# Optimization experiments

Hardware: AMD Instinct MI355X
Metric: run time of the kernel (lower is better)

## Reference

```python
import jax, jax.numpy as jnp
from jax import lax


D_MODEL = 1024
BATCH = 16
SEQ = 2048
DEPTH = 4
DEC_BATCH = 8
DEC_SEQ = 2048

HEAD_DIM = 64
HGRN_WIDTH = (3 * D_MODEL) // 8
HGRN_HEADS = HGRN_WIDTH // HEAD_DIM
RWKV_WIDTH = (3 * D_MODEL) // 8
RWKV_HEADS = RWKV_WIDTH // HEAD_DIM
CONV_WIDTH = D_MODEL - HGRN_WIDTH - RWKV_WIDTH
DECAY_LORA = 32
ICLR_LORA = 32
GATE_LORA = 64
CONV_KERNEL = 31
CONV_PAD = (CONV_KERNEL - 1) // 2
FFN_HIDDEN = 4 * D_MODEL
CHUNK = 32
LN_EPS = 1e-5
RMS_EPS = 1e-6
GN_EPS = 64e-5
DN_ALPHA = (2 * DEPTH) ** 0.25
DN_BETA = (8 * DEPTH) ** -0.25

N_HGRN_COLS = 5 * HGRN_WIDTH
N_RWKV_COLS = 3 * RWKV_WIDTH + 2 * DECAY_LORA + 2 * ICLR_LORA + GATE_LORA
N_CONV_COLS = 2 * CONV_WIDTH
N_IN = N_HGRN_COLS + N_RWKV_COLS + N_CONV_COLS
IN_SPLITS = (N_HGRN_COLS, N_HGRN_COLS + N_RWKV_COLS)
RWKV_SPLITS = (RWKV_WIDTH, 2 * RWKV_WIDTH, 3 * RWKV_WIDTH,
               3 * RWKV_WIDTH + 2 * DECAY_LORA,
               3 * RWKV_WIDTH + 2 * DECAY_LORA + 2 * ICLR_LORA)


def _layer_norm(x, g, b, eps=LN_EPS):
    xf = x.astype(jnp.float32)
    mu = jnp.mean(xf, -1, keepdims=True)
    var = jnp.mean(jnp.square(xf - mu), -1, keepdims=True)
    return ((xf - mu) * lax.rsqrt(var + eps) * g.astype(jnp.float32) + b.astype(jnp.float32)).astype(x.dtype)


def _fwd_bwd(t2):
    return jnp.stack([t2[0], jnp.flip(t2[1], axis=1)])


def _hgrn2_chunkwise(q, log_f, k, v):
    *lead, L, K = q.shape
    V = v.shape[-1]
    n = L // CHUNK
    def blk(t):
        return t.reshape(*lead, n, CHUNK, t.shape[-1])
    q, log_f, k, v = blk(q), blk(log_f), blk(k), blk(v)
    lam = jnp.cumsum(log_f, axis=-2)
    lam_end = lam[..., -1:, :]
    q_dec = q * jnp.exp(lam)
    k_inv = k * jnp.exp(-lam)
    k_end = k * jnp.exp(lam_end - lam)
    upto_t = jnp.tril(jnp.ones((CHUNK, CHUNK), dtype=bool))
    scores = jnp.where(upto_t, jnp.einsum('...tk,...sk->...ts', q_dec, k_inv), 0.0)
    o_intra = jnp.einsum('...ts,...sv->...tv', scores, v)
    d_state = jnp.einsum('...sk,...sv->...kv', k_end, v)
    block_decay = jnp.exp(lam_end[..., 0, :])

    def step(S, inp):
        dec, dS = inp
        return dec[..., None] * S + dS, S

    s0 = jnp.zeros((*lead, K, V), jnp.float32)
    _, s_in = lax.scan(step, s0, (jnp.moveaxis(block_decay, -2, 0), jnp.moveaxis(d_state, -3, 0)))
    s_in = jnp.moveaxis(s_in, 0, -3)
    o_inter = jnp.einsum('...tk,...kv->...tv', q_dec, s_in)
    return (o_intra + o_inter).reshape(*lead, L, V)


def _hgrn2_mixer(cols, lb, norm_g):
    B, L, _ = cols.shape
    q, f_fw, f_bw, inp, g = jnp.split(cols.astype(jnp.float32), 5, axis=-1)
    lb = lb.astype(jnp.float32)[:, None, None, :]
    f = lb + (1.0 - lb) * jax.nn.sigmoid(jnp.stack([f_fw, f_bw]))

    def heads(t2):
        t2 = _fwd_bwd(t2)
        return t2.reshape(2, B, L, HGRN_HEADS, HEAD_DIM).transpose(0, 1, 3, 2, 4)

    o = _hgrn2_chunkwise(heads(jnp.stack([q, q])), heads(jnp.log(f)), heads(1.0 - f),
                         heads(jnp.stack([inp, inp])))
    o = o[0] + jnp.flip(o[1], axis=2)
    o = o.transpose(0, 2, 1, 3)
    o = o * lax.rsqrt(jnp.mean(jnp.square(o), -1, keepdims=True) + RMS_EPS) \
        * norm_g.astype(jnp.float32).reshape(HGRN_HEADS, HEAD_DIM)
    return o.reshape(B, L, HGRN_WIDTH) * jax.nn.silu(g)


def _rwkv7_step(S, inp):
    r, decay, k, v, kk, a = inp
    sa = jnp.einsum('dbhvk,dbhk->dbhv', S, -kk)
    S = S * decay[..., None, :] + sa[..., None] * (kk * a)[..., None, :] + v[..., None] * k[..., None, :]
    o = jnp.einsum('dbhvk,dbhk->dbhv', S, r)
    return S, o


def _rwkv7_mixer(cols, shift_mu, w0, w_up, a0, a_up, g_up, k_k, k_a, r_k, gn_g, gn_b):
    B, L, _ = cols.shape
    H, K, W = RWKV_HEADS, HEAD_DIM, RWKV_WIDTH
    u = cols.astype(jnp.float32)
    u_prev = jnp.pad(u[:, :-1], ((0, 0), (1, 0), (0, 0)))
    u_next = jnp.pad(u[:, 1:], ((0, 0), (0, 1), (0, 0)))
    u = u + shift_mu[0] * (u_prev - u) + shift_mu[1] * (u_next - u)
    r, k, v, wd, ad, gd = jnp.split(u, list(RWKV_SPLITS), axis=-1)
    wd = jnp.tanh(wd).reshape(B, L, 2, DECAY_LORA)
    ad = ad.reshape(B, L, 2, ICLR_LORA)
    w = -jax.nn.softplus(-(w0[:, None, None, :] + jnp.einsum('bldr,drc->dblc', wd, w_up))) - 0.5
    decay = jnp.exp(-jnp.exp(w.astype(jnp.float32)))
    a = jax.nn.sigmoid((a0[:, None, None, :] + jnp.einsum('bldr,drc->dblc', ad, a_up)).astype(jnp.float32))
    g = jnp.einsum('blr,rc->blc', jax.nn.sigmoid(gd), g_up).astype(jnp.float32)
    kk = (k * k_k).reshape(B, L, H, K)
    kk = (kk / jnp.maximum(jnp.linalg.norm(kk, axis=-1, keepdims=True), 1e-12)).reshape(B, L, W)
    k_dir = (k * (1.0 + (a - 1.0) * k_a)).astype(jnp.float32)

    def seq(t2):
        t2 = _fwd_bwd(t2.astype(jnp.float32))
        return jnp.moveaxis(t2.reshape(2, B, L, H, K), 2, 0)

    def shared(t):
        return seq(jnp.stack([t, t]))

    s0 = jnp.zeros((2, B, H, K, K), jnp.float32)
    _, o = lax.scan(_rwkv7_step, s0, (shared(r), seq(decay), seq(k_dir), shared(v), shared(kk), seq(a)))
    o = jnp.moveaxis(o, 0, 2)
    o = o[0] + jnp.flip(o[1], axis=1)
    mu_o = jnp.mean(o, -1, keepdims=True)
    var_o = jnp.mean(jnp.square(o - mu_o), -1, keepdims=True)
    o = (o - mu_o) * lax.rsqrt(var_o + GN_EPS) * gn_g.reshape(H, K) + gn_b.reshape(H, K)
    rh = r.reshape(B, L, H, K)
    kh = (0.5 * (k_dir[0] + k_dir[1])).reshape(B, L, H, K)
    vh = v.reshape(B, L, H, K)
    bonus = jnp.sum(rh * kh * r_k, -1, keepdims=True) * vh
    return ((o + bonus).reshape(B, L, W) * g).astype(jnp.float32)


def _conv_mixer(cols, conv_w, conv_b, ln_g, ln_b):
    val, gate = jnp.split(cols, 2, axis=-1)
    z = val * jax.nn.sigmoid(gate)
    z = lax.conv_general_dilated(z, conv_w[:, None, :], window_strides=(1,),
                                 padding=[(CONV_PAD, CONV_PAD)],
                                 dimension_numbers=('NWC', 'WIO', 'NWC'),
                                 feature_group_count=CONV_WIDTH) + conv_b
    return jax.nn.silu(_layer_norm(z, ln_g, ln_b))


def _encode(x, ln_in_g, ln_in_b, hgrn_lb_logits, w_in, hgrn_norm_g, rwkv_shift_mu, rwkv_w0,
            rwkv_w_up, rwkv_a0, rwkv_a_up, rwkv_g_up, rwkv_k_k, rwkv_k_a, rwkv_r_k, rwkv_gn_g,
            rwkv_gn_b, conv_w, conv_b, conv_ln_g, conv_ln_b, w_out, ln1_g, ln1_b, w_ffn_up,
            w_ffn_down, ln2_g, ln2_b):
    x = _layer_norm(x, ln_in_g, ln_in_b)
    lb_all = jnp.cumsum(jax.nn.softmax(hgrn_lb_logits.astype(jnp.float32), axis=1), axis=1)[:, :DEPTH]
    for l in range(DEPTH):
        proj = jnp.einsum('bld,dn->bln', x, w_in[l])
        h_cols, r_cols, c_cols = jnp.split(proj, list(IN_SPLITS), axis=-1)
        y_h = _hgrn2_mixer(h_cols, lb_all[:, l], hgrn_norm_g[l]).astype(x.dtype)
        y_r = _rwkv7_mixer(r_cols, rwkv_shift_mu[l], rwkv_w0[l], rwkv_w_up[l], rwkv_a0[l],
                           rwkv_a_up[l], rwkv_g_up[l], rwkv_k_k[l], rwkv_k_a[l], rwkv_r_k[l],
                           rwkv_gn_g[l], rwkv_gn_b[l]).astype(x.dtype)
        y_c = _conv_mixer(c_cols, conv_w[l], conv_b[l], conv_ln_g[l], conv_ln_b[l]).astype(x.dtype)
        mix = jnp.concatenate([y_h, y_r, y_c], axis=-1)
        x = _layer_norm(DN_ALPHA * x + jnp.einsum('bld,de->ble', mix, w_out[l]), ln1_g[l], ln1_b[l])
        hid = jnp.square(jax.nn.relu(jnp.einsum('bld,df->blf', x, w_ffn_up[l])))
        x = _layer_norm(DN_ALPHA * x + jnp.einsum('blf,fd->bld', hid, w_ffn_down[l]), ln2_g[l], ln2_b[l])
    return x


def setup_inputs(seed: int = 0) -> dict:
    key = jax.random.key(seed)
    ks = jax.random.split(key, 32)
    f32 = jnp.float32
    D, W, R, C = D_MODEL, HGRN_WIDTH, RWKV_WIDTH, CONV_WIDTH

    def nrm(k, shape, scale):
        return scale * jax.random.normal(k, shape, f32)

    return {
        'x_prompt': nrm(ks[0], (BATCH, SEQ, D), 1.0),
        'x_sample': nrm(ks[1], (DEC_BATCH, DEC_SEQ, D), 1.0),
        'ln_in_g': 1.0 + nrm(ks[2], (D,), 0.02),
        'ln_in_b': nrm(ks[3], (D,), 0.02),
        'hgrn_lb_logits': nrm(ks[4], (2, DEPTH + 1, W), 0.1),
        'w_in': nrm(ks[5], (DEPTH, D, N_IN), D ** -0.5),
        'hgrn_norm_g': 1.0 + nrm(ks[6], (DEPTH, W), 0.02),
        'rwkv_shift_mu': jax.random.uniform(ks[7], (DEPTH, 2, N_RWKV_COLS), f32, 0.0, 0.5),
        'rwkv_w0': jax.random.uniform(ks[8], (DEPTH, 2, R), f32, -3.0, 1.0),
        'rwkv_w_up': nrm(ks[9], (DEPTH, 2, DECAY_LORA, R), 0.1 * DECAY_LORA ** -0.5),
        'rwkv_a0': nrm(ks[10], (DEPTH, 2, R), 0.5),
        'rwkv_a_up': nrm(ks[11], (DEPTH, 2, ICLR_LORA, R), 0.1 * ICLR_LORA ** -0.5),
        'rwkv_g_up': nrm(ks[12], (DEPTH, GATE_LORA, R), GATE_LORA ** -0.5),
        'rwkv_k_k': 0.85 + nrm(ks[13], (DEPTH, R), 0.05),
        'rwkv_k_a': 1.0 + nrm(ks[14], (DEPTH, R), 0.05),
        'rwkv_r_k': nrm(ks[15], (DEPTH, RWKV_HEADS, HEAD_DIM), 0.1),
        'rwkv_gn_g': 1.0 + nrm(ks[16], (DEPTH, R), 0.02),
        'rwkv_gn_b': nrm(ks[17], (DEPTH, R), 0.02),
        'conv_w': nrm(ks[18], (DEPTH, CONV_KERNEL, C), CONV_KERNEL ** -0.5),
        'conv_b': nrm(ks[19], (DEPTH, C), 0.02),
        'conv_ln_g': 1.0 + nrm(ks[20], (DEPTH, C), 0.02),
        'conv_ln_b': nrm(ks[21], (DEPTH, C), 0.02),
        'w_out': nrm(ks[22], (DEPTH, D, D), DN_BETA * D ** -0.5),
        'ln1_g': 1.0 + nrm(ks[23], (DEPTH, D), 0.02),
        'ln1_b': nrm(ks[24], (DEPTH, D), 0.02),
        'w_ffn_up': nrm(ks[25], (DEPTH, D, FFN_HIDDEN), DN_BETA * D ** -0.5),
        'w_ffn_down': nrm(ks[26], (DEPTH, FFN_HIDDEN, D), DN_BETA * FFN_HIDDEN ** -0.5),
        'ln2_g': 1.0 + nrm(ks[27], (DEPTH, D), 0.02),
        'ln2_b': nrm(ks[28], (DEPTH, D), 0.02),
    }


def reference(x_prompt, x_sample, ln_in_g, ln_in_b, hgrn_lb_logits, w_in, hgrn_norm_g, rwkv_shift_mu,
              rwkv_w0, rwkv_w_up, rwkv_a0, rwkv_a_up, rwkv_g_up, rwkv_k_k, rwkv_k_a, rwkv_r_k,
              rwkv_gn_g, rwkv_gn_b, conv_w, conv_b, conv_ln_g, conv_ln_b, w_out, ln1_g, ln1_b,
# ... rest of the reference not shown
```

## Files before the change

### kernel.hip

```cpp
#include <hip/hip_runtime.h>
#include <hip/hip_cooperative_groups.h>
#include <cstdio>
#include <cstdint>
namespace cg = cooperative_groups;

#define LAS __attribute__((address_space(3)))
typedef unsigned short bf16_t;
typedef short bf16x8 __attribute__((ext_vector_type(8)));
typedef float f32x4 __attribute__((ext_vector_type(4)));
typedef unsigned u32x4 __attribute__((ext_vector_type(4)));
typedef unsigned u32x2 __attribute__((ext_vector_type(2)));

constexpr int D = 1024, SEQL = 2048, NSEQ = 24, MROWS = NSEQ * SEQL, DEPTH = 4, FFN = 4096;
constexpr int NIN = 3776, NINP = 3840, PS = 4096;
constexpr int RW = 384, NRW = 1344;
constexpr int P_YC = 0, P_Q = 256, P_I = 640, P_FF = 1024, P_FB = 1408, P_G = 1792;
constexpr int P_RW = 2176, P_R = P_RW, P_K = P_RW + 384, P_V = P_RW + 768, P_WD = P_RW + 1152, P_AD = P_RW + 1216, P_GD = P_RW + 1280;
constexpr int P_CV = 3520, P_CG = 3776;
constexpr float LN_EPS = 1e-5f, RMS_EPS = 1e-6f, GN_EPS = 64e-5f;
constexpr float DN_ALPHA = 1.681792830507429f;

constexpr size_t OFF_WIN = 0, SZ_WIN = (size_t)NINP * D * 2;
constexpr size_t OFF_WOUT = OFF_WIN + SZ_WIN, SZ_WOUT = (size_t)D * D * 2;
constexpr size_t OFF_WUP = OFF_WOUT + SZ_WOUT, SZ_WUP = (size_t)FFN * D * 2;
// ... 46 lines not shown
#define XB_TOP      3328
#define XB_TOPGEN   3392
#define XCD_BAR_WORDS 3456
#define XB_SPIN_CAP (1u << 22)
__device__ __forceinline__ unsigned xb_ld(unsigned* p)              { return __hip_atomic_load(p, __ATOMIC_RELAXED, __HIP_MEMORY_SCOPE_AGENT); }
__device__ __forceinline__ unsigned xb_add(unsigned* p, unsigned v) { return __hip_atomic_fetch_add(p, v, __ATOMIC_RELAXED, __HIP_MEMORY_SCOPE_AGENT); }
__device__ __forceinline__ unsigned xb_xcc_id() { return (unsigned)__builtin_amdgcn_s_getreg((3 << 11) | 20) & 0xFu; }
#define XB_SPIN(cond, bar) do { unsigned _sp = 0; while (cond) { __builtin_amdgcn_s_sleep(1); \
    if ((++_sp & 255u) == 0u) { if (xb_ld(&(bar)[XB_TMO])) break; if (_sp > XB_SPIN_CAP) { atomicAdd(&(bar)[XB_TMO], 1u); break; } } } } while (0)
struct XcdBarrier { unsigned* bar; unsigned x; volatile LAS unsigned* st; };
__device__ __forceinline__ XcdBarrier xcd_barrier_post(unsigned* bar, volatile LAS unsigned* st) {
    XcdBarrier b; b.bar = bar; b.x = xb_xcc_id(); b.st = st;
    if (threadIdx.x == 0) (void)xb_add(&bar[XB_XCNT(b.x)], 1u);
    return b;
}
__device__ __forceinline__ void xcd_barrier_complete(unsigned* bar, unsigned x, unsigned& nloc, unsigned& nx) {
    const unsigned G = gridDim.x * gridDim.y * gridDim.z;
    unsigned sum, cnt, mine, sp = 0u;
    for (;;) {
        sum = 0u; cnt = 0u; mine = 0u;
#pragma unroll
        for (unsigned j = 0; j < 16; ++j) { const unsigned c = xb_ld(&bar[XB_XCNT(j)]); sum += c; cnt += (c > 0u) ? 1u : 0u; mine = (j == x) ? c : mine; }
        if (sum == G) break;
        __builtin_amdgcn_s_sleep(1);
        if ((++sp & 255u) == 0u) { if (xb_ld(&bar[XB_TMO])) break; if (sp > XB_SPIN_CAP) { atomicAdd(&bar[XB_TMO], 1u); break; } }
    }
    nloc = mine > 0u ? mine : 1u; nx = cnt > 0u ? cnt : 1u;
}
__device__ __forceinline__ void xcd_barrier(const XcdBarrier& b) {
    asm volatile("s_waitcnt vmcnt(0)" ::: "memory");
    __syncthreads();
    if (threadIdx.x == 0) {
        unsigned* bar = b.bar;
        __builtin_amdgcn_s_waitcnt(0);
        unsigned nloc = b.st[0], nx = b.st[1];
        if (nloc == 0u) { xcd_barrier_complete(bar, b.x, nloc, nx); b.st[0] = nloc; b.st[1] = nx; }
        const unsigned old = xb_add(&bar[XB_XSUB(b.x)], 1u);
        const unsigned gen = old / nloc;
        if (old + 1u == (gen + 1u) * nloc) {
            __builtin_amdgcn_fence(__ATOMIC_RELEASE, "agent");
            asm volatile("s_waitcnt vmcnt(0)" ::: "memory");
            const unsigned og = xb_add(&bar[XB_TOP], 1u);
            const unsigned tg = og / nx;
            if (og + 1u == (tg + 1u) * nx) xb_add(&bar[XB_TOPGEN], 1u);
            else XB_SPIN(xb_ld(&bar[XB_TOPGEN]) == tg, bar);
            __builtin_amdgcn_fence(__ATOMIC_ACQUIRE, "agent");
            xb_add(&bar[XB_XGEN(b.x)], 1u);
            asm volatile("s_waitcnt vmcnt(0)" ::: "memory");
        } else {
            XB_SPIN(xb_ld(&bar[XB_XGEN(b.x)]) == gen, bar);
            __builtin_amdgcn_fence(__ATOMIC_ACQUIRE, "agent");
            asm volatile("s_waitcnt vmcnt(0)" ::: "memory");
        }
    }
    __syncthreads();
}

namespace pg8 {
constexpr int BM = 256, BK = 64, HALF = 128, HTB = HALF * BK * 2, STAGE_BYTES = 8 * HTB, NXCD = 8, WGM = 8;
__device__ __forceinline__ int lds_byte(int r, int c) { const int st = (r >> 4) * 2 + (c >> 5), rr = r & 15, cc = c & 31, ob = rr * 64 + cc * 2; return st * 1024 + (ob ^ (((ob >> 9) & 1) << 5)); }
__device__ __forceinline__ void stage_rc(int b, int& R, int& C) { const int st = b / 1024, sb = b % 1024, swz = sb ^ (((sb >> 9) & 1) << 5); R = (st >> 1) * 16 + swz / 64; C = (st & 1) * 32 + (swz % 64) / 2; }
__device__ __forceinline__ int perm32(int rho) { const int n = rho >> 4, i = rho & 15; return 8 * (i >> 2) + 4 * n + (i & 3); }
struct Unit { int pm, pn; };
struct Gemm { const bf16_t* A; const bf16_t* Bt; int M, N, K, lda; };
struct StaticOrder {
    int nM, nN, nwg, G, c;
    __device__ void init(int M, int N, int G_, int c_) { nM = M / BM; nN = N / BM; nwg = nM * nN; G = G_; c = c_; }
    __device__ bool next(int i, Unit& u) const {
        const long L = (long)i * G + c; if (L >= nwg) return false;
        int wgid = (int)L; { const int q = nwg / NXCD, r = nwg % NXCD, xcd = wgid % NXCD, off = wgid / NXCD; wgid = (xcd < r ? xcd * (q + 1) : r * (q + 1) + (xcd - r) * q) + off; }
        const int nig = WGM * nN, gid = wgid / nig, fm = gid * WGM, gsz = (nM - fm) < WGM ? (nM - fm) : WGM;
        u.pm = fm + ((wgid % nig) % gsz); u.pn = (wgid % nig) / gsz; return true;
    }
};
__device__ __forceinline__ unsigned cvt_pk_bf16(float lo, float hi) { unsigned r; asm volatile("v_cvt_pk_bf16_f32 %0, %1, %2" : "=v"(r) : "v"(lo), "v"(hi)); return r; }

template <int ACT  > struct EpiBf16 {
    static constexpr bool PERM = true;
    bf16_t* O; int ldc;
    __device__ __forceinline__ void operator()(const f32x4 (&acc)[2][2][4][2], const Unit& u, int wr, int wc, int fr, int fq) const {
        const int row0 = u.pm * BM + wr * 64 + fr; const int col0 = u.pn * BM + wc * 32 + 8 * fq;
#pragma unroll
        for (int ai = 0; ai < 2; ++ai)
#pragma unroll
            for (int m = 0; m < 4; ++m) { bf16_t* rowp = O + (size_t)(row0 + ai * HALF + m * 16) * ldc + col0;
#pragma unroll
                for (int bj = 0; bj < 2; ++bj) { f32x4 v0 = acc[ai][bj][m][0], v1 = acc[ai][bj][m][1];
                    if (ACT == 1) {
#pragma unroll
                        for (int j = 0; j < 4; ++j) { float a = fmaxf(v0[j], 0.f), b = fmaxf(v1[j], 0.f); v0[j] = a * a; v1[j] = b * b; } }
                    u32x4 w; w.x = cvt_pk_bf16(v0[0], v0[1]); w.y = cvt_pk_bf16(v0[2], v0[3]); w.z = cvt_pk_bf16(v1[0], v1[1]); w.w = cvt_pk_bf16(v1[2], v1[3]);
                    *(u32x4*)(rowp + bj * HALF) = w; } }
    }
};
struct EpiResid {
    static constexpr bool PERM = false;
    float* C; int ldc; float alpha;
    __device__ __forceinline__ void operator()(const f32x4 (&acc)[2][2][4][2], const Unit& u, int wr, int wc, int fr, int fq) const {
        const int row0 = u.pm * BM + wr * 64 + fr, col0 = u.pn * BM + wc * 32 + 4 * fq;
#pragma unroll
        for (int ai = 0; ai < 2; ++ai)
#pragma unroll
            for (int m = 0; m < 4; ++m) { float* rowp = C + (size_t)(row0 + ai * HALF + m * 16) * ldc + col0;
                f32x4 old[2][2];
#pragma unroll
                for (int bj = 0; bj < 2; ++bj)
#pragma unroll
                    for (int n = 0; n < 2; ++n) old[bj][n] = *(const f32x4*)(rowp + bj * HALF + n * 16);
#pragma unroll
                for (int bj = 0; bj < 2; ++bj)
#pragma unroll
                    for (int n = 0; n < 2; ++n) *(f32x4*)(rowp + bj * HALF + n * 16) = old[bj][n] * alpha + acc[ai][bj][m][n]; }
    }
};

template <class Epi, class Sched>
__device__ __forceinline__ void gemm_phase(LAS unsigned char* lds, const Gemm g, const Sched& S, const Epi& E) {
    const int tid = opaque_tid(), wid = __builtin_amdgcn_readfirstlane(tid >> 6), lane = tid & 63, wr = wid >> 2, wc = wid & 3, fr = lane & 15, fq = lane >> 4;
    const int K = g.K, nt = K / BK, lda = g.lda;
    unsigned voffA[2], voffB[2];
#pragma unroll
    for (int i = 0; i < 2; ++i) { int R, C; stage_rc(tid * 16 + i * 8192, R, C); const int Rb = Epi::PERM ? ((R & ~31) + perm32(R & 31)) : R;
        voffA[i] = (unsigned)(R * lda + C) * 2u; voffB[i] = (unsigned)(Rb * K + C) * 2u; }
    const size_t kstep = (size_t)(BK * 2);
    const size_t hstepA = (size_t)HALF * lda * 2, hstepB = (size_t)HALF * K * 2;
    const size_t tstepA = 2 * hstepA, tstepB = 2 * hstepB;
    const unsigned ldsw = (unsigned)wid * 1024u;
    const int aoff = lds_byte(wr * 64 + fr, fq * 8), boff = lds_byte(wc * 32 + fr, fq * 8);
#define PG8_SA(b, h) (((b) * 2 + (h)) * HTB)
#define PG8_SB(b, h) ((4 + (b) * 2 + (h)) * HTB)
#define PG8_STAGE(bufoff, gbase, voff) do { _Pragma("unroll") for (int _i = 0; _i < 2; ++_i) \
        __builtin_amdgcn_global_load_lds((const unsigned*)((const char*)(gbase) + (voff)[_i]), (LAS unsigned*)(lds + (bufoff) + ldsw + _i * 8192), 16, 0, 0); } while (0)
#define PG8_LDA(dst, b, h) do { _Pragma("unroll") for (int m = 0; m < 4; ++m) _Pragma("unroll") for (int k = 0; k < 2; ++k) dst[m][k] = *(const LAS bf16x8*)(lds + PG8_SA(b, h) + aoff + m * 2048 + k * 1024); } while (0)
#define PG8_LDB(dst, b, h) do { _Pragma("unroll") for (int n = 0; n < 2; ++n) _Pragma("unroll") for (int k = 0; k < 2; ++k) dst[n][k] = *(const LAS bf16x8*)(lds + PG8_SB(b, h) + boff + n * 2048 + k * 1024); } while (0)
#define PG8_MMA(ai, bj, At, Bt) do { __builtin_amdgcn_s_setprio(1); _Pragma("unroll") for (int m = 0; m < 4; ++m) _Pragma("unroll") for (int n = 0; n < 2; ++n) _Pragma("unroll") for (int k = 0; k < 2; ++k) \
        acc[ai][bj][m][n] = __builtin_amdgcn_mfma_f32_16x16x32_bf16(Bt[n][k], At[m][k], acc[ai][bj][m][n], 0, 0, 0); __builtin_amdgcn_s_setprio(0); } while (0)
#define PG8_WAIT_V(n) asm volatile("s_waitcnt vmcnt(" #n ")" ::: "memory")
#define PG8_WAIT_L(n) asm volatile("s_waitcnt lgkmcnt(" #n ")" ::: "memory")
#define PG8_BAR __builtin_amdgcn_s_barrier()
#define PG8_SCHED __builtin_amdgcn_sched_barrier(0)
    Unit cur, nxt; int ui = 0;
    if (!S.next(0, cur)) return;
    f32x4 acc[2][2][4][2];
#pragma unroll
    for (int a = 0; a < 2; ++a)
#pragma unroll
        for (int b = 0; b < 2; ++b)
#pragma unroll
            for (int m = 0; m < 4; ++m)
#pragma unroll
                for (int n = 0; n < 2; ++n) acc[a][b][m][n] = (f32x4){0.f, 0.f, 0.f, 0.f};
    bf16x8 At[4][2], B0[2][2], B1[2][2];
    const char* cA = (const char*)g.A + (size_t)cur.pm * tstepA; const char* cB = (const char*)g.Bt + (size_t)cur.pn * tstepB;
    PG8_STAGE(PG8_SB(0, 0), cB, voffB); PG8_STAGE(PG8_SA(0, 0), cA, voffA); PG8_STAGE(PG8_SB(0, 1), cB + hstepB, voffB); PG8_STAGE(PG8_SA(0, 1), cA + hstepA, voffA);
    if (wr == 1) PG8_BAR;
    PG8_WAIT_V(4); PG8_BAR;
    PG8_STAGE(PG8_SB(1, 0), cB + kstep, voffB); PG8_STAGE(PG8_SA(1, 0), cA + kstep, voffA); PG8_STAGE(PG8_SB(1, 1), cB + hstepB + kstep, voffB);
    PG8_WAIT_V(6); PG8_BAR;
    for (;;) {
        const bool has_next = S.next(ui + 1, nxt);
        const char* nA = has_next ? (const char*)g.A + (size_t)nxt.pm * tstepA : cA; const char* nB = has_next ? (const char*)g.Bt + (size_t)nxt.pn * tstepB : cB;
        for (int t = 0; t < nt; t += 2) {
            const bool last = (t == nt - 2);
            const char* a1 = cA + (size_t)(t + 1) * kstep;
            const char* a2 = last ? nA : cA + (size_t)(t + 2) * kstep; const char* b2 = last ? nB : cB + (size_t)(t + 2) * kstep;
            const char* a3 = a2 + kstep; const char* b3 = b2 + kstep;
            PG8_LDB(B0, 0, 0); PG8_SCHED; PG8_LDA(At, 0, 0); PG8_STAGE(PG8_SA(1, 1), a1 + hstepA, voffA);
            PG8_WAIT_L(8); PG8_BAR; PG8_WAIT_L(0); PG8_MMA(0, 0, At, B0); PG8_BAR; PG8_SCHED;
            PG8_LDB(B1, 0, 1); PG8_STAGE(PG8_SB(0, 0), b2, voffB);
            PG8_BAR; PG8_WAIT_L(0); PG8_MMA(0, 1, At, B1); PG8_BAR;
            PG8_LDA(At, 0, 1); PG8_STAGE(PG8_SA(0, 0), a2, voffA);
            PG8_BAR; PG8_WAIT_L(0); PG8_MMA(1, 0, At, B0); PG8_BAR; PG8_SCHED;
            PG8_STAGE(PG8_SB(0, 1), b2 + hstepB, voffB);
            PG8_WAIT_V(6); PG8_BAR; PG8_MMA(1, 1, At, B1); PG8_BAR;
            PG8_LDB(B0, 1, 0); PG8_SCHED; PG8_LDA(At, 1, 0); PG8_STAGE(PG8_SA(0, 1), a2 + hstepA, voffA);
            PG8_WAIT_L(8); PG8_BAR; PG8_WAIT_L(0); PG8_MMA(0, 0, At, B0); PG8_BAR; PG8_SCHED;
            PG8_LDB(B1, 1, 1); PG8_STAGE(PG8_SB(1, 0), b3, voffB);
            PG8_BAR; PG8_WAIT_L(0); PG8_MMA(0, 1, At, B1); PG8_BAR;
            PG8_LDA(At, 1, 1); PG8_STAGE(PG8_SA(1, 0), a3, voffA);
            PG8_BAR; PG8_WAIT_L(0); PG8_MMA(1, 0, At, B0); PG8_BAR; PG8_SCHED;
            PG8_STAGE(PG8_SB(1, 1), b3 + hstepB, voffB);
            PG8_WAIT_V(6); PG8_BAR; PG8_MMA(1, 1, At, B1); PG8_BAR;
        }
        E(acc, cur, wr, wc, fr, fq);
        if (!has_next) break;
#pragma unroll
        for (int a = 0; a < 2; ++a)
#pragma unroll
            for (int b = 0; b < 2; ++b)
#pragma unroll
                for (int m = 0; m < 4; ++m)
#pragma unroll
                    for (int n = 0; n < 2; ++n) acc[a][b][m][n] = (f32x4){0.f, 0.f, 0.f, 0.f};
        cur = nxt; cA = nA; cB = nB; ++ui;
    }
    PG8_WAIT_V(0);
    if (wr == 0) PG8_BAR;
    PG8_BAR;
#undef PG8_SA
#undef PG8_SB
#undef PG8_STAGE
#undef PG8_LDA
#undef PG8_LDB
#undef PG8_MMA
#undef PG8_WAIT_V
#undef PG8_WAIT_L
#undef PG8_BAR
#undef PG8_SCHED
}
}

__device__ __forceinline__ void transpose_item(const float* W, int Nsrc, int ksrc0, int nsrc0, bf16_t* WT, int K, int k0, int n0, LAS float* scr, int lane) {
#pragma unroll 8
    for (int i = 0; i < 32; ++i) { const int kk = 2 * i + (lane >> 5);
        scr[kk * 33 + (lane & 31)] = nsrc0 >= 0 ? W[(size_t)(ksrc0 + kk) * Nsrc + nsrc0 + (lane & 31)] : 0.f; }
    asm volatile("s_waitcnt lgkmcnt(0)" ::: "memory");
    const int c = lane & 7;
#pragma unroll
    for (int j = 0; j < 4; ++j) { const int n = (lane >> 3) + 8 * j; const LAS float* s = scr + (8 * c) * 33 + n;
        u32x4 o; o.x = pk2(s[0 * 33], s[1 * 33]); o.y = pk2(s[2 * 33], s[3 * 33]); o.z = pk2(s[4 * 33], s[5 * 33]); o.w = pk2(s[6 * 33], s[7 * 33]);
        *(u32x4*)(WT + (size_t)(n0 + n) * K + k0 + 8 * c) = o; }
    asm volatile("s_waitcnt lgkmcnt(0)" ::: "memory");
}
__device__ __forceinline__ int win_colmap(int n0) {
    if (n0 < 384) return n0;
    if (n0 < 768) return 1152 + (n0 - 384);
    if (n0 < 1152) return 384 + (n0 - 768);
    if (n0 < 1536) return 768 + (n0 - 1152);
    if (n0 < NIN) return n0;
    return -1;
}
__device__ __forceinline__ void convert_weights(const Params& p, int l, LAS unsigned char* lds, int widx, int nw) {
    const int tid_ = opaque_tid(); const int wave = tid_ >> 6, lane = tid_ & 63;
    LAS float* scr = (LAS float*)(lds + wave * 8448);
    bf16_t* win_t = (bf16_t*)(p.ws + OFF_WIN); bf16_t* wout_t = (bf16_t*)(p.ws + OFF_WOUT); bf16_t* wup_t = (bf16_t*)(p.ws + OFF_WUP); bf16_t* wdn_t = (bf16_t*)(p.ws + OFF_WDN);
    const float* w_in = p.in[5] + (size_t)l * D * NIN; const float* w_out = p.in[22] + (size_t)l * D * D;
    const float* w_up = p.in[25] + (size_t)l * D * FFN; const float* w_dn = p.in[26] + (size_t)l * FFN * D;
    constexpr int I_IN = (D / 64) * (NINP / 32), I_OUT = (D / 64) * (D / 32), I_UP = (D / 64) * (FFN / 32), I_DN = (FFN / 64) * (D / 32);
    for (int it = widx; it < I_IN + I_OUT + I_UP + I_DN; it += nw) {
        int r = it;
        if (r < I_IN) { const int nb = NINP / 32, kb = r / nb, n0 = (r % nb) * 32; transpose_item(w_in, NIN, kb * 64, win_colmap(n0), win_t, D, kb * 64, n0, scr, lane); continue; } r -= I_IN;
        if (r < I_OUT) { const int nb = D / 32, kb = r / nb, n0 = (r % nb) * 32, k0 = kb * 64; const int ks = k0 < 256 ? 768 + k0 : k0 - 256;
            transpose_item(w_out, D, ks, n0, wout_t, D, k0, n0, scr, lane); continue; } r -= I_OUT;
        if (r < I_UP) { const int nb = FFN / 32, kb = r / nb, n0 = (r % nb) * 32; transpose_item(w_up, FFN, kb * 64, n0, wup_t, D, kb * 64, n0, scr, lane); continue; } r -= I_UP;
        { const int nb = D / 32, kb = r / nb, n0 = (r % nb) * 32; transpose_item(w_dn, D, kb * 64, n0, wdn_t, FFN, kb * 64, n0, scr, lane); }
    }
}

__device__ __forceinline__ void ln_row(const float* src, float* dst32, bf16_t* dstb, const float* g, const float* b, int lane_) {
    int lane = lane_; asm volatile("" : "+v"(lane));
    const f32x4* xr = (const f32x4*)src + lane;
    f32x4 v[4]; float s = 0.f;
#pragma unroll
    for (int j = 0; j < 4; ++j) { v[j] = xr[64 * j]; s += (v[j].x + v[j].y) + (v[j].z + v[j].w); }
    const float mean = wave_sum(s) * (1.f / D); float s2 = 0.f;
#pragma unroll
    for (int j = 0; j < 4; ++j) { v[j] = v[j] - mean; s2 += (v[j].x * v[j].x + v[j].y * v[j].y) + (v[j].z * v[j].z + v[j].w * v[j].w); }
    const float rstd = rsqrtf(wave_sum(s2) * (1.f / D) + LN_EPS);
#pragma unroll
    for (int j = 0; j < 4; ++j) {
        const f32x4 gg = ((const f32x4*)g)[lane + 64 * j], bb = ((const f32x4*)b)[lane + 64 * j];
        f32x4 o = v[j] * rstd * gg + bb;
        ((f32x4*)dst32)[lane + 64 * j] = o;
        u32x2 w; w.x = pk2(o.x, o.y); w.y = pk2(o.z, o.w);
        ((u32x2*)dstb)[lane + 64 * j] = w;
    }
}

__device__ __forceinline__ void ln_row2(const float* src0, const float* src1, float* d0, float* d1, bf16_t* b0, bf16_t* b1, const float* g, const float* b, int lane_) {
    int lane = lane_; asm volatile("" : "+v"(lane));
    const f32x4* x0 = (const f32x4*)src0 + lane; const f32x4* x1 = (const f32x4*)src1 + lane;
    f32x4 v[4], u[4]; float s = 0.f, t = 0.f;
#pragma unroll
    for (int j = 0; j < 4; ++j) { v[j] = x0[64 * j]; u[j] = x1[64 * j]; }
#pragma unroll
    for (int j = 0; j < 4; ++j) { s += (v[j].x + v[j].y) + (v[j].z + v[j].w); t += (u[j].x + u[j].y) + (u[j].z + u[j].w); }
    const float m0 = wave_sum(s) * (1.f / D), m1 = wave_sum(t) * (1.f / D); float s2 = 0.f, t2 = 0.f;
#pragma unroll
    for (int j = 0; j < 4; ++j) { v[j] = v[j] - m0; u[j] = u[j] - m1; s2 += (v[j].x * v[j].x + v[j].y * v[j].y) + (v[j].z * v[j].z + v[j].w * v[j].w); t2 += (u[j].x * u[j].x + u[j].y * u[j].y) + (u[j].z * u[j].z + u[j].w * u[j].w); }
    const float r0 = rsqrtf(wave_sum(s2) * (1.f / D) + LN_EPS), r1 = rsqrtf(wave_sum(t2) * (1.f / D) + LN_EPS);
#pragma unroll
    for (int j = 0; j < 4; ++j) {
        const f32x4 gg = ((const f32x4*)g)[lane + 64 * j], bb = ((const f32x4*)b)[lane + 64 * j];
        const f32x4 o0 = v[j] * r0 * gg + bb, o1 = u[j] * r1 * gg + bb;
        ((f32x4*)d0)[lane + 64 * j] = o0; ((f32x4*)d1)[lane + 64 * j] = o1;
        u32x2 w0, w1; w0.x = pk2(o0.x, o0.y); w0.y = pk2(o0.z, o0.w); w1.x = pk2(o1.x, o1.y); w1.y = pk2(o1.z, o1.w);
        ((u32x2*)b0)[lane + 64 * j] = w0; ((u32x2*)b1)[lane + 64 * j] = w1;
    }
}

#define DSR128(dst, addr, off) asm volatile("ds_read_b128 %0, %1 offset:%2" : "=v"(dst) : "v"(addr), "n"(off))
#define DSR32(dst, addr, off) asm volatile("ds_read_b32 %0, %1 offset:%2" : "=v"(dst) : "v"(addr), "n"(off))
#define LGKM0() do { asm volatile("s_waitcnt lgkmcnt(0)" ::: "memory"); __builtin_amdgcn_sched_barrier(0); } while (0)
#define SCHEDB __builtin_amdgcn_sched_barrier(0)
__device__ __forceinline__ float xsum32(float x) { auto r = __builtin_amdgcn_permlane32_swap(__float_as_uint(x), __float_as_uint(x), false, false); return __uint_as_float(r[0]) + __uint_as_float(r[1]); }
__device__ __forceinline__ float xsum16(float x) { auto r = __builtin_amdgcn_permlane16_swap(__float_as_uint(x), __float_as_uint(x), false, false); return __uint_as_float(r[0]) + __uint_as_float(r[1]); }

constexpr int RTC = 32;
#define RW_ISSUE(BUF, bk, bv, vvn) do { \
    DSR128(BUF[0], bk, 0); DSR128(BUF[1], bk, 16); DSR128(BUF[2], bk, 32); DSR128(BUF[3], bk, 48); \
    DSR128(BUF[4], bk, 256); DSR128(BUF[5], bk, 272); DSR128(BUF[6], bk, 288); DSR128(BUF[7], bk, 304); \
    DSR128(BUF[8], bk, 512); DSR128(BUF[9], bk, 528); DSR128(BUF[10], bk, 544); DSR128(BUF[11], bk, 560); \
    DSR128(BUF[12], bk, 768); DSR128(BUF[13], bk, 784); DSR128(BUF[14], bk, 800); DSR128(BUF[15], bk, 816); \
    DSR32(vvn, bv, 1024); } while (0)
#define RW_COMPUTE(BUF) do { \
    f32x4 sacc = S4[0] * BUF[0] + S4[1] * BUF[1]; sacc += S4[2] * BUF[2] + S4[3] * BUF[3]; \
    const float sa = xsum16(xsum32((sacc.x + sacc.y) + (sacc.z + sacc.w))); \
    f32x4 oacc = (f32x4){0.f, 0.f, 0.f, 0.f}; \
    _Pragma("unroll") for (int i_ = 0; i_ < 4; ++i_) { f32x4 sv = S4[i_] + (sa * BUF[4 + i_] + vv * BUF[8 + i_]); S4[i_] = sv; oacc += sv * BUF[12 + i_]; } \
    oval = xsum16(xsum32((oacc.x + oacc.y) + (oacc.z + oacc.w))); } while (0)

__device__ __forceinline__ void rwkv_scan_wg(const Params& p, int l, int pairIdx, LAS unsigned char* lds) {
    const int tid = opaque_tid(), wave = tid >> 6, lane = tid & 63;
    const int b = pairIdx / 6, h = pairIdx % 6;
    LAS float* ring = (LAS float*)lds;
    LAS float* lam = (LAS float*)(lds + 81920);
    const int dir = wave >> 2, rq = wave & 3;
    const int c = h * 64 + lane;
    const bf16_t* proj = (const bf16_t*)(p.ws + OFF_PROJ);
    bf16_t* o_r = (bf16_t*)(p.ws + OFF_T);
    constexpr int NCH = SEQL / RTC;
    const int kp = lane >> 4, row = lane & 15, v0 = rq * 16 + row;
    f32x4 S4[4];
#pragma unroll
    for (int k = 0; k < 4; ++k) S4[k] = (f32x4){0.f, 0.f, 0.f, 0.f};
    f32x4 A[16], B[16]; float vv = 0.f, vvn = 0.f, oval = 0.f;
    const unsigned ring_addr = (unsigned)(unsigned long long)ring + (unsigned)(dir * RTC * 1280);
    const unsigned lam_addr = (unsigned)(unsigned long long)lam + (unsigned)(dir * 4 * 256) + kp * 64;
    const unsigned offk = ring_addr + kp * 64, offv = ring_addr + v0 * 4;
    bf16_t* orow = o_r + ((size_t)dir * MROWS + (size_t)b * SEQL) * RW + h * 64 + v0;
    const float w0c = p.in[8][(l * 2 + dir) * RW + c], a0c = p.in[10][(l * 2 + dir) * RW + c];
    const float kkc = p.in[13][l * RW + c], kac = p.in[14][l * RW + c];
    const float* mu0 = p.in[7] + (size_t)(l * 2 + 0) * NRW; const float* mu1 = mu0 + NRW;
    const float mr0 = mu0[c], mr1 = mu1[c], mk0 = mu0[384 + c], mk1 = mu1[384 + c], mv0 = mu0[768 + c], mv1 = mu1[768 + c];
    const int lcol = lane < 32 ? 1152 + dir * 32 + lane : 1216 + dir * 32 + (lane - 32);
    const float ml0 = mu0[lcol], ml1 = mu1[lcol];
    bf16x8 Bw[4], Ba[4];
    {   const float* wu = p.in[9] + (size_t)((l * 2 + dir) * 32) * RW + h * 64 + (lane & 15); const float* au = p.in[11] + (size_t)((l * 2 + dir) * 32) * RW + h * 64 + (lane & 15);
#pragma unroll
        for (int ct = 0; ct < 4; ++ct)
#pragma unroll
            for (int jj = 0; jj < 8; ++jj) { const int r = (lane >> 4) * 8 + jj;
                Bw[ct][jj] = (short)f2bf(wu[(size_t)r * RW + ct * 16]); Ba[ct][jj] = (short)f2bf(au[(size_t)r * RW + ct * 16]); } }
#define RW_PREFETCH(CH) do { const int s0_ = (CH) * RTC + rq * 8; const int tlo_ = dir ? SEQL - 8 - s0_ : s0_; \
    _Pragma("unroll") for (int q = 0; q < 10; ++q) { int tr = tlo_ - 1 + q; tr = tr < 0 ? 0 : (tr >= SEQL ? SEQL - 1 : tr); \
        const bf16_t* pr = proj + ((size_t)b * SEQL + tr) * PS; \
        asm volatile("global_load_ushort %0, %1, off" : "+v"(pfd) : "v"(pr + P_R + c)); asm volatile("global_load_ushort %0, %1, off" : "+v"(pfd) : "v"(pr + P_K + c)); \
        asm volatile("global_load_ushort %0, %1, off" : "+v"(pfd) : "v"(pr + P_V + c)); asm volatile("global_load_ushort %0, %1, off" : "+v"(pfd) : "v"(pr + P_RW + lcol)); } } while (0)
    unsigned pfd = 0u;
    for (int chunk = 0; chunk < NCH; ++chunk) {
        {
            const int s0 = chunk * RTC + rq * 8;
            const int tlo = dir ? SEQL - 8 - s0 : s0;
            float rr[10], rk_[10], rv[10], rl[10];
#pragma unroll
            for (int q = 0; q < 10; ++q) {
                const int tr = tlo - 1 + q; const bool ok = (tr >= 0) && (tr < SEQL);
                const bf16_t* pr = proj + ((size_t)b * SEQL + (ok ? tr : 0)) * PS; const float m = ok ? 1.f : 0.f;
                rr[q] = m * bf2f(pr[P_R + c]); rk_[q] = m * bf2f(pr[P_K + c]); rv[q] = m * bf2f(pr[P_V + c]); rl[q] = m * bf2f(pr[P_RW + lcol]);
            }
            float rs[8], ks[8], vs[8], lo[8];
#pragma unroll
            for (int i = 0; i < 8; ++i) {
                const float rc = dir ? rr[8 - i] : rr[i + 1], rp = dir ? rr[7 - i] : rr[i], rn = dir ? rr[9 - i] : rr[i + 2];
                const float kc = dir ? rk_[8 - i] : rk_[i + 1], kp_ = dir ? rk_[7 - i] : rk_[i], kn = dir ? rk_[9 - i] : rk_[i + 2];
                const float vc = dir ? rv[8 - i] : rv[i + 1], vp = dir ? rv[7 - i] : rv[i], vn = dir ? rv[9 - i] : rv[i + 2];
                const float lc = dir ? rl[8 - i] : rl[i + 1], lp = dir ? rl[7 - i] : rl[i], ln = dir ? rl[9 - i] : rl[i + 2];
                rs[i] = rc + mr0 * (rp - rc) + mr1 * (rn - rc);
                ks[i] = kc + mk0 * (kp_ - kc) + mk1 * (kn - kc);
                vs[i] = vc + mv0 * (vp - vc) + mv1 * (vn - vc);
                lo[i] = lc + ml0 * (lp - lc) + ml1 * (ln - lc);
            }
            LAS unsigned short* xs = (LAS unsigned short*)(lds + 86016 + wave * 4096);
#pragma unroll
            for (int i = 0; i < 8; ++i) {
                const float e2 = __expf(2.f * lo[i]); const float th = 1.f - 2.f / (e2 + 1.f);
                xs[i * 64 + lane] = (unsigned short)f2bf(lane < 32 ? th : lo[i]);
            }
            const bf16x8 Aw = *(const LAS bf16x8*)(xs + (lane & 15) * 64 + (lane >> 4) * 8);
            const bf16x8 Aa = *(const LAS bf16x8*)(xs + (lane & 15) * 64 + 32 + (lane >> 4) * 8);
            f32x4 Dw[4], Da[4];
#pragma unroll
            for (int ct = 0; ct < 4; ++ct) {
                Dw[ct] = __builtin_amdgcn_mfma_f32_16x16x32_bf16(Aw, Bw[ct], (f32x4){0.f, 0.f, 0.f, 0.f}, 0, 0, 0);
                Da[ct] = __builtin_amdgcn_mfma_f32_16x16x32_bf16(Aa, Ba[ct], (f32x4){0.f, 0.f, 0.f, 0.f}, 0, 0, 0);
            }
            LAS float* wsf = (LAS float*)xs;
            if (lane < 32) {
#pragma unroll
                for (int ct = 0; ct < 4; ++ct)
#pragma unroll
                    for (int jj = 0; jj < 4; ++jj) {
                        wsf[((lane >> 4) * 4 + jj) * 64 + ct * 16 + (lane & 15)] = Dw[ct][jj];
                        wsf[(8 + (lane >> 4) * 4 + jj) * 64 + ct * 16 + (lane & 15)] = Da[ct][jj];
                    }
            }
            float lamr = 0.f;
#pragma unroll
            for (int i = 0; i < 8; ++i) {
                const int sl = rq * 8 + i;
                const float wpre = w0c + wsf[i * 64 + lane], apre = a0c + wsf[(8 + i) * 64 + lane];
                const float w = -__logf(1.f + __expf(-wpre)) - 0.5f;
                const float ew = __expf(w);
                const float a = sigmoidf_(apre);
                float kk = ks[i] * kkc; const float n2 = wave_sum(kk * kk); kk = kk / fmaxf(sqrtf(n2), 1e-12f);
                const float kd = ks[i] * (1.f + (a - 1.f) * kac);
                const float Lprev = __expf(-lamr); lamr += ew; const float Lcur = __expf(-lamr), Linv = __expf(lamr);
                LAS float* o = ring + (size_t)((dir * RTC + sl) * 5) * 64;
                o[0 * 64 + lane] = -kk * Lprev; o[1 * 64 + lane] = kk * a * Linv; o[2 * 64 + lane] = kd * Linv; o[3 * 64 + lane] = rs[i] * Lcur; o[4 * 64 + lane] = vs[i];
            }
            lam[(dir * 4 + rq) * 64 + lane] = __expf(-lamr);
        }
        __syncthreads();
        if (chunk + 1 < NCH) RW_PREFETCH(chunk + 1);
        {
            RW_ISSUE(A, offk, offv, vvn);
#pragma unroll 1
            for (int sub = 0; sub < 4; ++sub) {
#pragma unroll 1
                for (int it = 0; it < 4; ++it) {
                    const int sl = sub * 8 + it * 2;
                    const unsigned bk1 = offk + (sl + 1) * 1280, bv1 = offv + (sl + 1) * 1280, bk2 = bk1 + 1280, bv2 = bv1 + 1280;
                    const int s = chunk * RTC + sl;
                    LGKM0(); vv = vvn; RW_ISSUE(B, bk1, bv1, vvn); SCHEDB; RW_COMPUTE(A); SCHEDB;
                    if (kp == 0) { const int t = dir ? SEQL - 1 - s : s; orow[(size_t)t * RW] = (bf16_t)f2bf(oval); }
                    LGKM0(); vv = vvn; RW_ISSUE(A, bk2, bv2, vvn); SCHEDB; RW_COMPUTE(B); SCHEDB;
                    if (kp == 0) { const int t = dir ? SEQL - 2 - s : s + 1; orow[(size_t)t * RW] = (bf16_t)f2bf(oval); }
                }
                {   f32x4 L0, L1, L2, L3; const unsigned la = lam_addr + sub * 256;
                    DSR128(L0, la, 0); DSR128(L1, la, 16); DSR128(L2, la, 32); DSR128(L3, la, 48);
                    LGKM0();
                    S4[0] *= L0; S4[1] *= L1; S4[2] *= L2; S4[3] *= L3; SCHEDB; }
            }
            LGKM0();
            asm volatile("s_waitcnt vmcnt(0)" : "+v"(pfd) :: "memory");
        }
        __syncthreads();
    }
}

constexpr int TC = 16;
#define HG_ISSUE(BUF, bk, Q) do { \
    DSR128(BUF[0], bk, Q); DSR128(BUF[1], bk, Q + 16); DSR128(BUF[2], bk, Q + 32); DSR128(BUF[3], bk, Q + 48); \
    DSR128(BUF[4], bk, 256 + Q); DSR128(BUF[5], bk, 256 + Q + 16); DSR128(BUF[6], bk, 256 + Q + 32); DSR128(BUF[7], bk, 256 + Q + 48); \
    DSR128(BUF[8], bk, 512 + Q); DSR128(BUF[9], bk, 512 + Q + 16); DSR128(BUF[10], bk, 512 + Q + 32); DSR128(BUF[11], bk, 512 + Q + 48); } while (0)
#define HG_HALF(BUF, J) do { _Pragma("unroll") for (int i_ = 0; i_ < 4; ++i_) { \
    f32x4 sv = S4[4 * (J) + i_] * BUF[i_] + BUF[4 + i_] * iv; S4[4 * (J) + i_] = sv; oacc += sv * BUF[8 + i_]; } } while (0)

__device__ __forceinline__ void hgrn_scan_wg(const Params& p, int l, int grp, LAS unsigned char* lds) {
    const int tid = opaque_tid(), wave = tid >> 6, lane = tid & 63;
    constexpr int HTC = 16, NCH = SEQL / HTC;
    LAS float* ring = (LAS float*)lds;
    LAS float* lbt = (LAS float*)(lds + 4 * HTC * 4 * 64 * 4);
    bf16_t* proj = (bf16_t*)(p.ws + OFF_PROJ);
    for (int i = tid; i < 2 * RW; i += 512) { const int dr = i / RW, cc = i % RW; const float* lg = p.in[4] + (size_t)dr * 5 * RW + cc;
        float e[5], mx = -1e30f;
#pragma unroll
        for (int j = 0; j < 5; ++j) { e[j] = lg[j * RW]; mx = fmaxf(mx, e[j]); }
        float sum = 0.f, cum = 0.f;
#pragma unroll
        for (int j = 0; j < 5; ++j) { e[j] = __expf(e[j] - mx); sum += e[j]; if (j <= l) cum += e[j]; }
        lbt[i] = cum / sum; }
    __syncthreads();
    const int j = wave >> 1, half = wave & 1, kp = lane >> 5, col = half * 32 + (lane & 31);
    const int cch = grp * 4 + j;
    const int cdir = cch & 1, cb = (cch >> 1) / 6, chh = (cch >> 1) % 6;
    bf16_t* orow = proj + (size_t)cb * SEQL * PS + (cdir ? P_FB : P_FF) + chh * 64 + col;
    const bf16_t* prow = proj + (size_t)cb * SEQL * PS + chh * 64 + lane;
    const float lb = lbt[cdir * RW + chh * 64 + lane];
    f32x4 S4[8];
#pragma unroll
    for (int k = 0; k < 8; ++k) S4[k] = (f32x4){0.f, 0.f, 0.f, 0.f};
    f32x4 A[12], B[12], oacc = (f32x4){0.f, 0.f, 0.f, 0.f}; float iv = 0.f, ivn = 0.f;
    const unsigned ring_addr = (unsigned)(unsigned long long)ring;
    const unsigned cbase = ring_addr + (unsigned)((j * HTC) * 1024);
    const unsigned offk = cbase + kp * 128, offv = cbase + col * 4;
    for (int chunk = 0; chunk < NCH; ++chunk) {
        {
            float qv[8], fv[8], ivv[8];
#pragma unroll
            for (int i = 0; i < 8; ++i) {
                const int sl = half * 8 + i, s = chunk * HTC + sl, t = cdir ? SEQL - 1 - s : s;
                const bf16_t* pr = prow + (size_t)t * PS;
                qv[i] = bf2f(pr[P_Q]); fv[i] = bf2f(pr[cdir ? P_FB : P_FF]); ivv[i] = bf2f(pr[P_I]);
            }
#pragma unroll
            for (int i = 0; i < 8; ++i) {
                const int sl = half * 8 + i;
                const float f = lb + (1.f - lb) * sigmoidf_(fv[i]);
                LAS float* o = ring + (size_t)((j * HTC + sl) * 4) * 64;
                o[lane] = f; o[64 + lane] = 1.f - f; o[128 + lane] = qv[i]; o[192 + lane] = ivv[i];
            }
        }
        __syncthreads();
        {
            HG_ISSUE(A, offk, 0); DSR32(ivn, offv, 768);
#pragma unroll 1
            for (int sl = 0; sl < HTC; ++sl) {
                const unsigned bk = offk + sl * 1024, nbk = bk + 1024, nbv = offv + (sl + 1) * 1024;
                LGKM0(); iv = ivn; HG_ISSUE(B, bk, 64); SCHEDB; oacc = (f32x4){0.f, 0.f, 0.f, 0.f}; HG_HALF(A, 0); SCHEDB;
                LGKM0(); HG_ISSUE(A, nbk, 0); DSR32(ivn, nbv, 768); SCHEDB; HG_HALF(B, 1); SCHEDB;
                const float oval = xsum32((oacc.x + oacc.y) + (oacc.z + oacc.w));
                const int s = chunk * HTC + sl, t = cdir ? SEQL - 1 - s : s;
                if (kp == 0) orow[(size_t)t * PS] = (bf16_t)f2bf(oval);
            }
            LGKM0();
        }
        __syncthreads();
    }
}

__device__ __forceinline__ void conv_wg(const Params& p, int l, int first, int stride, LAS unsigned char* lds) {
    const int tid = opaque_tid(), wave = tid >> 6, lane = tid & 63;
    LAS float* z = (LAS float*)lds;
    LAS float* ot = (LAS float*)(lds + 62 * 256 * 4);
    bf16_t* proj = (bf16_t*)(p.ws + OFF_PROJ);
    const int ch = tid & 255, half = tid >> 8;
    float w[31];
#pragma unroll
    for (int j = 0; j < 31; ++j) w[j] = p.in[18][(size_t)(l * 31 + j) * 256 + ch];
    const float cb = p.in[19][l * 256 + ch];
    const f32x4 lg = ((const f32x4*)(p.in[20] + l * 256))[lane], lbv = ((const f32x4*)(p.in[21] + l * 256))[lane];
    for (int tile = first; tile < MROWS / 32; tile += stride) {
        const int row0 = tile * 32, b = row0 / SEQL, t0 = row0 % SEQL;
        {
            float zv[31], zg[31];
#pragma unroll
            for (int i = 0; i < 31; ++i) { const int r = half + 2 * i, t = t0 - 15 + r; const bool ok = (t >= 0) && (t < SEQL);
                const bf16_t* pr = proj + ((size_t)b * SEQL + (ok ? t : 0)) * PS; zv[i] = ok ? bf2f(pr[P_CV + ch]) : 0.f; zg[i] = bf2f(pr[P_CG + ch]); }
#pragma unroll
            for (int i = 0; i < 31; ++i) z[(half + 2 * i) * 256 + ch] = zv[i] * sigmoidf_(zg[i]);
        }
        __syncthreads();
#pragma unroll 4
        for (int tt = 0; tt < 16; ++tt) { const int tok = half * 16 + tt; float acc = cb;
#pragma unroll
            for (int j = 0; j < 31; ++j) acc += w[j] * z[(tok + j) * 256 + ch];
            ot[tok * 256 + ch] = acc; }
        __syncthreads();
#pragma unroll
        for (int q = 0; q < 4; ++q) { const int tok = wave * 4 + q;
            f32x4 v = *(const LAS f32x4*)(ot + tok * 256 + lane * 4);
            const float mean = wave_sum((v.x + v.y) + (v.z + v.w)) * (1.f / 256.f);
            v = v - mean;
            const float var = wave_sum((v.x * v.x + v.y * v.y) + (v.z * v.z + v.w * v.w)) * (1.f / 256.f);
            const float rstd = rsqrtf(var + LN_EPS);
            f32x4 y = v * rstd * lg + lbv;
            y.x = y.x * sigmoidf_(y.x); y.y = y.y * sigmoidf_(y.y); y.z = y.z * sigmoidf_(y.z); y.w = y.w * sigmoidf_(y.w);
            u32x2 wv; wv.x = pk2(y.x, y.y); wv.y = pk2(y.z, y.w);
// ... 181 lines not shown
```

Measured before the change: 13.49 ms.

## Restructure GEMM main loop into four paired-MMA phases and add wave fences

```diff
diff --git a/kernel.hip b/kernel.hip
--- a/kernel.hip
+++ b/kernel.hip
@@ -222,9 +222,9 @@
                 for (int n = 0; n < 2; ++n) acc[a][b][m][n] = (f32x4){0.f, 0.f, 0.f, 0.f};
     bf16x8 At[4][2], B0[2][2], B1[2][2];
     const char* cA = (const char*)g.A + (size_t)cur.pm * tstepA; const char* cB = (const char*)g.Bt + (size_t)cur.pn * tstepB;
-    PG8_STAGE(PG8_SB(0, 0), cB, voffB); PG8_STAGE(PG8_SA(0, 0), cA, voffA); PG8_STAGE(PG8_SB(0, 1), cB + hstepB, voffB); PG8_STAGE(PG8_SA(0, 1), cA + hstepA, voffA);
+    PG8_STAGE(PG8_SB(0, 0), cB, voffB); PG8_STAGE(PG8_SB(0, 1), cB + hstepB, voffB); PG8_STAGE(PG8_SA(0, 0), cA, voffA); PG8_STAGE(PG8_SA(0, 1), cA + hstepA, voffA);
     if (wr == 1) PG8_BAR;
-    PG8_WAIT_V(4); PG8_BAR;
+    PG8_WAIT_V(2); PG8_BAR;
     PG8_STAGE(PG8_SB(1, 0), cB + kstep, voffB); PG8_STAGE(PG8_SA(1, 0), cA + kstep, voffA); PG8_STAGE(PG8_SB(1, 1), cB + hstepB + kstep, voffB);
     PG8_WAIT_V(6); PG8_BAR;
     for (;;) {
@@ -235,23 +235,16 @@
             const char* a1 = cA + (size_t)(t + 1) * kstep;
             const char* a2 = last ? nA : cA + (size_t)(t + 2) * kstep; const char* b2 = last ? nB : cB + (size_t)(t + 2) * kstep;
             const char* a3 = a2 + kstep; const char* b3 = b2 + kstep;
-            PG8_LDB(B0, 0, 0); PG8_SCHED; PG8_LDA(At, 0, 0); PG8_STAGE(PG8_SA(1, 1), a1 + hstepA, voffA);
-            PG8_WAIT_L(8); PG8_BAR; PG8_WAIT_L(0); PG8_MMA(0, 0, At, B0); PG8_BAR; PG8_SCHED;
-            PG8_LDB(B1, 0, 1); PG8_STAGE(PG8_SB(0, 0), b2, voffB);
-            PG8_BAR; PG8_WAIT_L(0); PG8_MMA(0, 1, At, B1); PG8_BAR;
-            PG8_LDA(At, 0, 1); PG8_STAGE(PG8_SA(0, 0), a2, voffA);
-            PG8_BAR; PG8_WAIT_L(0); PG8_MMA(1, 0, At, B0); PG8_BAR; PG8_SCHED;
-            PG8_STAGE(PG8_SB(0, 1), b2 + hstepB, voffB);
-            PG8_WAIT_V(6); PG8_BAR; PG8_MMA(1, 1, At, B1); PG8_BAR;
-            PG8_LDB(B0, 1, 0); PG8_SCHED; PG8_LDA(At, 1, 0); PG8_STAGE(PG8_SA(0, 1), a2 + hstepA, voffA);
-            PG8_WAIT_L(8); PG8_BAR; PG8_WAIT_L(0); PG8_MMA(0, 0, At, B0); PG8_BAR; PG8_SCHED;
-            PG8_LDB(B1, 1, 1); PG8_STAGE(PG8_SB(1, 0), b3, voffB);
-            PG8_BAR; PG8_WAIT_L(0); PG8_MMA(0, 1, At, B1); PG8_BAR;
-            PG8_LDA(At, 1, 1); PG8_STAGE(PG8_SA(1, 0), a3, voffA);
-            PG8_BAR; PG8_WAIT_L(0); PG8_MMA(1, 0, At, B0); PG8_BAR; PG8_SCHED;
-            PG8_STAGE(PG8_SB(1, 1), b3 + hstepB, voffB);
-            PG8_WAIT_V(6); PG8_BAR; PG8_MMA(1, 1, At, B1); PG8_BAR;
-        }
+            PG8_LDB(B0, 0, 0); PG8_LDB(B1, 0, 1); PG8_SCHED; PG8_LDA(At, 0, 0); PG8_STAGE(PG8_SA(1, 1), a1 + hstepA, voffA);
+            PG8_WAIT_V(8); PG8_WAIT_L(0); PG8_BAR; PG8_MMA(0, 0, At, B0); PG8_MMA(0, 1, At, B1); PG8_BAR; PG8_SCHED;
+            PG8_LDA(At, 0, 1); PG8_STAGE(PG8_SB(0, 0), b2, voffB); PG8_STAGE(PG8_SB(0, 1), b2 + hstepB, voffB); PG8_STAGE(PG8_SA(0, 0), a2, voffA);
+            PG8_WAIT_V(8); PG8_WAIT_L(0); PG8_BAR; PG8_MMA(1, 0, At, B0); PG8_MMA(1, 1, At, B1); PG8_BAR; PG8_SCHED;
+            PG8_LDB(B0, 1, 0); PG8_LDB(B1, 1, 1); PG8_SCHED; PG8_LDA(At, 1, 0); PG8_STAGE(PG8_SA(0, 1), a2 + hstepA, voffA);
+            PG8_WAIT_V(8); PG8_WAIT_L(0); PG8_BAR; PG8_MMA(0, 0, At, B0); PG8_MMA(0, 1, At, B1); PG8_BAR; PG8_SCHED;
+            PG8_LDA(At, 1, 1); PG8_STAGE(PG8_SB(1, 0), b3, voffB); PG8_STAGE(PG8_SB(1, 1), b3 + hstepB, voffB); PG8_STAGE(PG8_SA(1, 0), a3, voffA);
+            PG8_WAIT_V(8); PG8_WAIT_L(0); PG8_BAR; PG8_MMA(1, 0, At, B0); PG8_MMA(1, 1, At, B1); PG8_BAR; PG8_SCHED;
+        }
+        if (wr == 0) PG8_BAR;
         E(acc, cur, wr, wc, fr, fq);
         if (!has_next) break;
 #pragma unroll
@@ -263,9 +256,9 @@
 #pragma unroll
                     for (int n = 0; n < 2; ++n) acc[a][b][m][n] = (f32x4){0.f, 0.f, 0.f, 0.f};
         cur = nxt; cA = nA; cB = nB; ++ui;
+        if (wr == 1) PG8_BAR;
     }
     PG8_WAIT_V(0);
-    if (wr == 0) PG8_BAR;
     PG8_BAR;
 #undef PG8_SA
 #undef PG8_SB
@@ -363,6 +356,7 @@
 #define DSR32(dst, addr, off) asm volatile("ds_read_b32 %0, %1 offset:%2" : "=v"(dst) : "v"(addr), "n"(off))
 #define LGKM0() do { asm volatile("s_waitcnt lgkmcnt(0)" ::: "memory"); __builtin_amdgcn_sched_barrier(0); } while (0)
 #define SCHEDB __builtin_amdgcn_sched_barrier(0)
+#define WAVE_FENCE() do { __builtin_amdgcn_fence(__ATOMIC_RELEASE, "wavefront"); __builtin_amdgcn_wave_barrier(); __builtin_amdgcn_fence(__ATOMIC_ACQUIRE, "wavefront"); } while (0)
 __device__ __forceinline__ float xsum32(float x) { auto r = __builtin_amdgcn_permlane32_swap(__float_as_uint(x), __float_as_uint(x), false, false); return __uint_as_float(r[0]) + __uint_as_float(r[1]); }
 __device__ __forceinline__ float xsum16(float x) { auto r = __builtin_amdgcn_permlane16_swap(__float_as_uint(x), __float_as_uint(x), false, false); return __uint_as_float(r[0]) + __uint_as_float(r[1]); }
 
@@ -447,6 +441,7 @@
                 const float e2 = __expf(2.f * lo[i]); const float th = 1.f - 2.f / (e2 + 1.f);
                 xs[i * 64 + lane] = (unsigned short)f2bf(lane < 32 ? th : lo[i]);
             }
+            WAVE_FENCE();
             const bf16x8 Aw = *(const LAS bf16x8*)(xs + (lane & 15) * 64 + (lane >> 4) * 8);
             const bf16x8 Aa = *(const LAS bf16x8*)(xs + (lane & 15) * 64 + 32 + (lane >> 4) * 8);
             f32x4 Dw[4], Da[4];
@@ -456,6 +451,7 @@
                 Da[ct] = __builtin_amdgcn_mfma_f32_16x16x32_bf16(Aa, Ba[ct], (f32x4){0.f, 0.f, 0.f, 0.f}, 0, 0, 0);
             }
             LAS float* wsf = (LAS float*)xs;
+            WAVE_FENCE();
             if (lane < 32) {
 #pragma unroll
                 for (int ct = 0; ct < 4; ++ct)
@@ -465,6 +461,7 @@
                         wsf[(8 + (lane >> 4) * 4 + jj) * 64 + ct * 16 + (lane & 15)] = Da[ct][jj];
                     }
             }
+            WAVE_FENCE();
             float lamr = 0.f;
 #pragma unroll
             for (int i = 0; i < 8; ++i) {
```

Measured after the change: 13.35 ms. No clear change (-1.0%).
